# Optimization experiments

Hardware: AMD Instinct MI355X
Metric: run time of the kernel (lower is better)

## Reference

```python
import math
import jax, jax.numpy as jnp
from jax import lax

D_MODEL = 1024
BATCH = 8
SEQ = 2048
DEPTH = 1
DEC_BATCH = 32
DEC_SEQ = 1
PAST_LEN = 16384
PAGE_SIZE = 128

PLE_DIM = 256
GDN_HEADS = 8
GDN_DK = 64
GDN_DV = 64
GDN_WIDTH = GDN_HEADS * GDN_DV
GDN_QK_DIM = GDN_HEADS * GDN_DK
CONV_WIDTH = 4
CONV_DIM = 2 * GDN_QK_DIM + GDN_WIDTH
GDN_CHUNK = 64
MLA_HEADS = 8
MLA_NOPE = 64
MLA_ROPE = 32
MLA_VDIM = 64
MLA_QK = MLA_NOPE + MLA_ROPE
MLA_WIDTH = MLA_HEADS * MLA_VDIM
Q_LORA = 384
KV_LORA = 256
ROPE_THETA = 10000.0
ATTN_SCALE = MLA_QK ** -0.5
Q_BLOCK = 128
MIX_WIDTH = GDN_WIDTH + MLA_WIDTH
D_FF = -(-8 * D_MODEL // (3 * 256)) * 256
IN_SPLITS = (CONV_DIM, CONV_DIM + GDN_HEADS, CONV_DIM + 2 * GDN_HEADS,
             CONV_DIM + 2 * GDN_HEADS + GDN_WIDTH,
             CONV_DIM + 2 * GDN_HEADS + GDN_WIDTH + Q_LORA)
IN_DIM = IN_SPLITS[-1] + KV_LORA + MLA_ROPE
EPS = 1e-6


def rmsnorm(x, g):
    xf = x.astype(jnp.float32)
    y = xf * lax.rsqrt(jnp.mean(xf * xf, axis=-1, keepdims=True) + EPS)
    return (y * g.astype(jnp.float32)).astype(x.dtype)


def l2norm(x):
    xf = x.astype(jnp.float32)
    return xf * lax.rsqrt(jnp.sum(xf * xf, axis=-1, keepdims=True) + EPS)


def rope_tables(pos):
    half = MLA_ROPE // 2
    inv_freq = ROPE_THETA ** (-jnp.arange(half, dtype=jnp.float32) / half)
    ang = pos.astype(jnp.float32)[:, None] * inv_freq[None, :]
    return jnp.cos(ang), jnp.sin(ang)


def apply_rope(x, cos, sin):
    extra = x.ndim - 3
    c = cos.reshape(cos.shape[:1] + (1,) * extra + cos.shape[1:])
    s = sin.reshape(sin.shape[:1] + (1,) * extra + sin.shape[1:])
    xf = x.astype(jnp.float32)
    half = MLA_ROPE // 2
    x1, x2 = xf[..., :half], xf[..., half:]
    return jnp.concatenate([x1 * c - x2 * s, x1 * s + x2 * c], axis=-1).astype(x.dtype)


def split_in(z):
    return jnp.split(z, list(IN_SPLITS), axis=-1)


def causal_conv(ext, w):
    s = ext.shape[1] - (CONV_WIDTH - 1)
    y = ext[:, 0:s] * w[0]
    for j in range(1, CONV_WIDTH):
        y = y + ext[:, j:j + s] * w[j]
    return jax.nn.silu(y)


def gdn_prep(conv_out, a, b, a_log, dt_bias):
    bsz, s, _ = conv_out.shape
    q = l2norm(conv_out[..., :GDN_QK_DIM].reshape(bsz, s, GDN_HEADS, GDN_DK)) * (GDN_DK ** -0.5)
    k = l2norm(conv_out[..., GDN_QK_DIM:2 * GDN_QK_DIM].reshape(bsz, s, GDN_HEADS, GDN_DK))
    v = conv_out[..., 2 * GDN_QK_DIM:].reshape(bsz, s, GDN_HEADS, GDN_DV).astype(jnp.float32)
    g = -jnp.exp(a_log.astype(jnp.float32)) * jax.nn.softplus(a.astype(jnp.float32) + dt_bias.astype(jnp.float32))
    beta = jax.nn.sigmoid(b.astype(jnp.float32))
    return q, k, v, g, beta


def gdn_chunked(q, k, v, g, beta):
    bsz, s, h, dk = k.shape
    dv = v.shape[-1]
    c = GDN_CHUNK
    n = s // c

    def to_chunks(t):
        return jnp.moveaxis(t.reshape((bsz, n, c, h) + t.shape[3:]), 3, 1)

    q, k, v, g, beta = [to_chunks(t) for t in (q, k, v, g, beta)]
    gc = jnp.cumsum(g, axis=-1)
    tril = jnp.tril(jnp.ones((c, c), bool))
    strict = jnp.tril(jnp.ones((c, c), bool), -1)
    decay = jnp.exp(jnp.where(tril, gc[..., :, None] - gc[..., None, :], -jnp.inf))
    kb = k * beta[..., None]
    vb = v * beta[..., None]
    a_mat = jnp.where(strict, jnp.einsum('bhncd,bhnsd->bhncs', kb, k) * decay, 0.0)
    eye = jnp.eye(c, dtype=jnp.float32)
    t_inv = lax.linalg.triangular_solve(a_mat + eye, jnp.broadcast_to(eye, a_mat.shape), left_side=True, lower=True)
    u = t_inv @ vb
    w = t_inv @ (kb * jnp.exp(gc)[..., None])
    qk = jnp.einsum('bhncd,bhnsd->bhncs', q, k) * decay
    xs = tuple(jnp.moveaxis(t, 2, 0) for t in (q, k, u, w, gc, qk))

    def step(state, inp):
        q_c, k_c, u_c, w_c, g_c, qk_c = inp
        v_new = u_c - jnp.einsum('bhcd,bhde->bhce', w_c, state)
        o = jnp.einsum('bhcd,bhde->bhce', q_c * jnp.exp(g_c)[..., None], state) + jnp.einsum('bhcs,bhse->bhce', qk_c, v_new)
        g_last = g_c[..., -1]
        state = state * jnp.exp(g_last)[..., None, None] + jnp.einsum(
            'bhcd,bhce->bhde', k_c * jnp.exp(g_last[..., None] - g_c)[..., None], v_new)
        return state, o

    s0 = jnp.zeros((bsz, h, dk, dv), jnp.float32)
    s_fin, o = lax.scan(step, s0, xs)
    o = jnp.moveaxis(o, 0, 2).reshape(bsz, h, s, dv).transpose(0, 2, 1, 3)
    return o, s_fin


def gdn_recurrent(q, k, v, g, beta, s0):
    xs = tuple(jnp.moveaxis(t, 1, 0) for t in (q, k, v, g, beta))

    def step(state, inp):
        q_t, k_t, v_t, g_t, b_t = inp
        state = state * jnp.exp(g_t)[..., None, None]
        delta = (v_t - jnp.einsum('bhd,bhde->bhe', k_t, state)) * b_t[..., None]
        state = state + jnp.einsum('bhd,bhe->bhde', k_t, delta)
        return state, jnp.einsum('bhd,bhde->bhe', q_t, state)

    s_fin, o = lax.scan(step, s0.astype(jnp.float32), xs)
    return jnp.moveaxis(o, 0, 1), s_fin


def gdn_output(o, z, g_out):
    bsz, s = o.shape[:2]
    gate = jax.nn.silu(z.astype(jnp.float32).reshape(bsz, s, GDN_HEADS, GDN_DV))
    return (rmsnorm(o, g_out) * gate).reshape(bsz, s, GDN_WIDTH)


def mla_project(qa, kva, cos, sin, g_q_a, w_q_b, g_q_nope, g_q_rope, g_kv_a, g_k_rope):
    bsz, s = qa.shape[:2]
    q = (rmsnorm(qa, g_q_a) @ w_q_b).reshape(bsz, s, MLA_HEADS, MLA_QK)
    q_nope = rmsnorm(q[..., :MLA_NOPE], g_q_nope)
    q_rope = apply_rope(rmsnorm(q[..., MLA_NOPE:], g_q_rope), cos, sin)
    c_kv = rmsnorm(kva[..., :KV_LORA], g_kv_a)
    k_rope = apply_rope(rmsnorm(kva[..., KV_LORA:], g_k_rope), cos, sin)
    return q_nope, q_rope, c_kv, k_rope


def mla_expand(c_kv, w_kv_b, g_k_nope):
    kv = (c_kv @ w_kv_b).reshape(c_kv.shape[:-1] + (MLA_HEADS, MLA_NOPE + MLA_VDIM))
    return rmsnorm(kv[..., :MLA_NOPE], g_k_nope), kv[..., MLA_NOPE:]


def mla_prompt_attention(q_nope, q_rope, k_nope, k_rope, v):
    bsz, s, h, _ = q_nope.shape
    nb = s // Q_BLOCK
    qn = jnp.moveaxis(q_nope.reshape(bsz, nb, Q_BLOCK, h, MLA_NOPE), 1, 0)
    qr = jnp.moveaxis(q_rope.reshape(bsz, nb, Q_BLOCK, h, MLA_ROPE), 1, 0)
    key_pos = jnp.arange(s)
    kn = k_nope.astype(jnp.float32)
    kr = k_rope.astype(jnp.float32)
    vf = v.astype(jnp.float32)

    def block(args):
        qn_b, qr_b, i = args
        sc = (jnp.einsum('bqhd,bkhd->bhqk', qn_b.astype(jnp.float32), kn)
              + jnp.einsum('bqhd,bkd->bhqk', qr_b.astype(jnp.float32), kr)) * ATTN_SCALE
        qpos = i * Q_BLOCK + jnp.arange(Q_BLOCK)
        sc = jnp.where(qpos[:, None] >= key_pos[None, :], sc, -jnp.inf)
        p = jax.nn.softmax(sc, axis=-1)
        return jnp.einsum('bhqk,bkhd->bqhd', p, vf)

    o = lax.map(block, (qn, qr, jnp.arange(nb)))
    return jnp.moveaxis(o, 0, 1).reshape(bsz, s, h * MLA_VDIM)


def mla_sample_attention(q_nope, q_rope, ckv_new, kr_new, ckv_pool, kr_pool, page_table, w_kv_b, g_k_nope):
    bsz, t, h, _ = q_nope.shape
    qn = q_nope.astype(jnp.float32)
    qr = q_rope.astype(jnp.float32)

    def scores(k_nope, k_rope):
        return (jnp.einsum('bqhd,bkhd->bhqk', qn, k_nope.astype(jnp.float32))
                + jnp.einsum('bqhd,bkd->bhqk', qr, k_rope.astype(jnp.float32))) * ATTN_SCALE

    kn, vv = mla_expand(ckv_new, w_kv_b, g_k_nope)
    causal = jnp.tril(jnp.ones((t, t), bool))
    sc = jnp.where(causal, scores(kn, kr_new), -jnp.inf)
    m = sc.max(axis=-1)
    p = jnp.exp(sc - m[..., None])
    l = p.sum(axis=-1)
    acc = jnp.einsum('bhqk,bkhd->bhqd', p, vv.astype(jnp.float32))

    def page_step(carry, pages):
        m, l, acc = carry
        kn_p, v_p = mla_expand(ckv_pool[pages], w_kv_b, g_k_nope)
        sc_p = scores(kn_p, kr_pool[pages])
        m_new = jnp.maximum(m, sc_p.max(axis=-1))
        alpha = jnp.exp(m - m_new)
        p_p = jnp.exp(sc_p - m_new[..., None])
        l = l * alpha + p_p.sum(axis=-1)
        acc = acc * alpha[..., None] + jnp.einsum('bhqk,bkhd->bhqd', p_p, v_p.astype(jnp.float32))
        return (m_new, l, acc), None

    (m, l, acc), _ = lax.scan(page_step, (m, l, acc), page_table.T)
    o = acc / l[..., None]
    return o.transpose(0, 2, 1, 3).reshape(bsz, t, h * MLA_VDIM)


def layer_tail(h, o_mix, p, w_o, g_ffn, w_ffn_gate, w_ffn_up, w_ffn_down, g_ple, w_ple_gate, w_ple_proj):
    h = h + o_mix.astype(h.dtype) @ w_o
    u = rmsnorm(h, g_ffn)
    h = h + (jax.nn.silu(u @ w_ffn_gate) * (u @ w_ffn_up)) @ w_ffn_down
    gate = jax.nn.sigmoid(rmsnorm(h, g_ple) @ w_ple_gate)
    return h + (p.astype(h.dtype) @ w_ple_proj) * gate


def setup_inputs(seed: int = 0) -> dict:
    key = jax.random.key(seed)
    k = jax.random.split(key, 32)

    def nrm(i, shape, scale):
        return jax.random.normal(k[i], shape, jnp.float32) * scale

    def gain(i, n):
        return 1.0 + 0.02 * jax.random.normal(k[i], (DEPTH, n), jnp.float32)

    n_pages = PAST_LEN // PAGE_SIZE
    n_used = DEC_BATCH * n_pages
    n_phys = n_used + (n_used + 3) // 4
    page_table = jax.random.permutation(k[6], n_phys)[:n_used].reshape(DEC_BATCH, n_pages).astype(jnp.int32)
    a_log = jnp.log(jax.random.uniform(k[12], (DEPTH, GDN_HEADS), jnp.float32, 1.0, 16.0))
    dt = jnp.exp(jax.random.uniform(k[13], (DEPTH, GDN_HEADS), jnp.float32, math.log(1e-3), math.log(1e-1)))
    dt_bias = dt + jnp.log(-jnp.expm1(-dt))
# ... rest of the reference not shown
```

## Files before the change

### kernel.hip

```cpp
#include <hip/hip_runtime.h>
#include <stdint.h>
#include <cstdio>
#include <hip/hip_cooperative_groups.h>
namespace cg = cooperative_groups;


__device__ __forceinline__ int otid();
#define PG8_TID() otid()
namespace pg8 {
#define PG8_LAS __attribute__((address_space(3)))
typedef unsigned short bf16_t;
typedef short bf16x8 __attribute__((ext_vector_type(8)));
typedef float f32x4 __attribute__((ext_vector_type(4)));
typedef unsigned u32x4 __attribute__((ext_vector_type(4)));
constexpr int BM = 256, BK = 64, HALF = 128, HTB = HALF * BK * 2  , STAGE_BYTES = 8 * HTB, NXCD = 8, WGM = 8;

__host__ __device__ __forceinline__ int lds_byte(int r, int c) { const int st = (r >> 4) * 2 + (c >> 5), rr = r & 15, cc = c & 31, ob = rr * 64 + cc * 2; return st * 1024 + (ob ^ (((ob >> 9) & 1) << 5)); }
__host__ __device__ __forceinline__ void stage_rc(int b, int& R, int& C) { const int st = b / 1024, sb = b % 1024, swz = sb ^ (((sb >> 9) & 1) << 5); R = (st >> 1) * 16 + swz / 64; C = (st & 1) * 32 + (swz % 64) / 2; }
__host__ __device__ __forceinline__ int perm32(int rho) { const int n = rho >> 4, i = rho & 15; return 8 * (i >> 2) + 4 * n + (i & 3); }

struct Unit { int pm, pn; };
struct Gemm { const bf16_t* A; const bf16_t* Bt; int M, N, K; };

struct StaticOrder {
// ... 646 lines not shown
        {
            const int bsm = run - NPT / 8, row = NPT + bsm;
            bf16x8 w0[3], w1[3], w2[3], wcur[3];
#pragma unroll
            for (int c3 = 0; c3 < 3; ++c3) {
                const float* sp = a.state_conv + (size_t)bsm * 3 * 1536 + 512 * c3 + 8 * lane;
                float* cso = a.out + O_CSS + (size_t)bsm * 3 * 1536 + 512 * c3 + 8 * lane;
                float t0_[8], t1_[8], t2_[8], tc_[8];
#pragma unroll
                for (int e = 0; e < 8; ++e) { t0_[e] = sp[e]; t1_[e] = sp[1536 + e]; t2_[e] = sp[2 * 1536 + e]; }
                wcur[c3] = *(const bf16x8*)(a.Z() + (size_t)row * ZW + 512 * c3 + 8 * lane); bf8_to_f32(wcur[c3], tc_);
#pragma unroll
                for (int e = 0; e < 8; ++e) { cso[e] = t1_[e]; cso[1536 + e] = t2_[e]; cso[2 * 1536 + e] = tc_[e]; }
                w0[c3] = f32_to_bf8(t0_); w1[c3] = f32_to_bf8(t1_); w2[c3] = f32_to_bf8(t2_);
            }
            post_in_token(a, row, lane, wcs, w0, w1, w2, wcur, pin_load(a, row, lane), gn);
        }
    }
}

__device__ __forceinline__ void post_q_item(const MK& a, int idx, int lane) {
    const int row = idx >> 3, h = idx & 7;
    const float* q = a.Q() + (size_t)row * 768 + h * 96;
    float* o = a.qh() + ((size_t)row * 8 + h) * 96;
    const float v = q[lane];
    const float ss = wave_sum(v * v);
    o[lane] = v * rsqrtf(ss * (1.f / 64.f) + EPSV) * a.g_q_nope[lane];
    const float r = lane < 32 ? q[64 + lane] : 0.f;
    const float s2 = wave_sum(r * r);
    const float xn = lane < 32 ? r * rsqrtf(s2 * (1.f / 32.f) + EPSV) * a.g_q_rope[lane] : 0.f;
    const float other = __shfl_xor(xn, 16);
    const int i = lane & 15;
    const float* tb = a.ropecs() + (size_t)(row >= NPT ? 2048 : (row & 2047)) * 32;
    const float cs = tb[i], sn = tb[16 + i];
    const float ov = lane < 16 ? xn * cs - other * sn : other * sn + xn * cs;
    if (lane < 32) o[64 + lane] = ov;
}
__device__ __forceinline__ void post_kv_item(const MK& a, int idx, int lane) {
    const int row = idx >> 3, h = idx & 7;
    const float v = a.KV()[(size_t)row * 1024 + h * 128 + lane];
    const float ss = wave_sum(v * v);
    const float kn = v * rsqrtf(ss * (1.f / 64.f) + EPSV) * a.g_k_nope[lane];
    a.kh()[((size_t)row * 8 + h) * 64 + lane] = kn;
}

typedef float f32x16 __attribute__((ext_vector_type(16)));
typedef short s16x4 __attribute__((ext_vector_type(4)));
#define KST 104
#define VST 72
#define ATT_BUF (64 * KST * 2 + 64 * VST * 2)
__device__ __forceinline__ int crow32(int r, int hi) { return (r & 3) + 8 * (r >> 2) + 4 * hi; }
__device__ __forceinline__ s16x4 tr_read(const bf16_t* p) { return __builtin_bit_cast(s16x4, __builtin_amdgcn_ds_read_tr16_b64_v4i16((LAS s16x4*)(LAS void*)(unsigned)(size_t)p)); }
__device__ __forceinline__ bf16x8 pack8(const f32x16& x, int s) {
    u32x4 w; w.x = cvtpk(x[8 * s], x[8 * s + 1]); w.y = cvtpk(x[8 * s + 2], x[8 * s + 3]); w.z = cvtpk(x[8 * s + 4], x[8 * s + 5]); w.w = cvtpk(x[8 * s + 6], x[8 * s + 7]);
    return __builtin_bit_cast(bf16x8, w);
}
__device__ __forceinline__ void attn_block(const MK& a, int b, int h, int qb, char* smem) {
    const int tid = otid(), lane = tid & 63, wid = tid >> 6, r32 = lane & 31, hi = lane >> 5;
    const int qrow = qb * 256 + wid * 32 + r32;
    const int wq0 = qb * 256 + wid * 32;
    bf16x8 qf[6];
    {
        const float SCL = 0.14724445f;
        const bf16_t* Qg = a.qraw() + ((size_t)b * SEQ + qrow) * 768 + h * 96 + 8 * hi;
        float qv[6][8];
#pragma unroll
        for (int ds = 0; ds < 6; ++ds) bf8_to_f32(*(const bf16x8*)(Qg + 16 * ds), qv[ds]);
        float sn_ = 0.f, sr_ = 0.f;
#pragma unroll
        for (int j = 0; j < 8; ++j) { sn_ += qv[0][j] * qv[0][j] + qv[1][j] * qv[1][j] + qv[2][j] * qv[2][j] + qv[3][j] * qv[3][j]; sr_ += qv[4][j] * qv[4][j] + qv[5][j] * qv[5][j]; }
        sn_ = add_x32(sn_); sr_ = add_x32(sr_);
        const float rsn = rsqrtf(sn_ * (1.f / 64.f) + EPSV) * SCL, rsr = rsqrtf(sr_ * (1.f / 32.f) + EPSV);
#pragma unroll
        for (int ds = 0; ds < 4; ++ds) {
            float o[8];
#pragma unroll
            for (int j = 0; j < 8; ++j) o[j] = qv[ds][j] * rsn * a.g_q_nope[16 * ds + 8 * hi + j];
            qf[ds] = f32_to_bf8(o);
        }
        const float* tb = a.ropecs() + (size_t)qrow * 32 + 8 * hi;
        float o4[8], o5[8];
#pragma unroll
        for (int j = 0; j < 8; ++j) {
            const float x1 = qv[4][j] * rsr * a.g_q_rope[8 * hi + j], x2 = qv[5][j] * rsr * a.g_q_rope[16 + 8 * hi + j], cs = tb[j], sn = tb[16 + j];
            o4[j] = (x1 * cs - x2 * sn) * SCL; o5[j] = (x1 * sn + x2 * cs) * SCL;
        }
        qf[4] = f32_to_bf8(o4); qf[5] = f32_to_bf8(o5);
    }
    f32x16 o0, o1;
#pragma unroll
    for (int r = 0; r < 16; ++r) { o0[r] = 0.f; o1[r] = 0.f; }
    float m = 0.f, l = 0.f;
    f32x16 negm;
#pragma unroll
    for (int r = 0; r < 16; ++r) negm[r] = 0.f;
    const int nt = qb * 4 + 4;
    const int vr = tid >> 3, vc = tid & 7, rr_ = (tid >> 2) & 63, rc = tid & 3;
    const bf16_t* KVg = a.kvraw() + (size_t)b * SEQ * 1024 + h * 128 + (size_t)vr * 1024 + vc * 8;
    const bf16_t* KRg = a.krb() + (size_t)b * SEQ * 32 + (size_t)rr_ * 32 + rc * 8;
    float gk[8];
#pragma unroll
    for (int j = 0; j < 8; ++j) gk[j] = a.g_k_nope[8 * vc + j];
    bf16x8 kr0, kr1, vr0;
#define ATT_LOAD(tt) do { kr0 = *(const bf16x8*)(KVg + (size_t)(tt) * 64 * 1024); vr0 = *(const bf16x8*)(KVg + (size_t)(tt) * 64 * 1024 + 64); if (tid < 256) kr1 = *(const bf16x8*)(KRg + (size_t)(tt) * 64 * 32); } while (0)
#define ATT_STORE(buf) do { bf16_t* Ks_ = (bf16_t*)(smem + (buf) * ATT_BUF); bf16_t* Vs_ = Ks_ + 64 * KST; \
        float x_[8]; bf8_to_f32(kr0, x_); float ss_ = 0.f; _Pragma("unroll") for (int j = 0; j < 8; ++j) ss_ += x_[j] * x_[j]; \
        ss_ = sum8(ss_); const float rs_ = rsqrtf(ss_ * (1.f / 64.f) + EPSV); \
        _Pragma("unroll") for (int j = 0; j < 8; ++j) x_[j] *= rs_ * gk[j]; \
        *(bf16x8*)(Ks_ + vr * KST + vc * 8) = f32_to_bf8(x_); *(bf16x8*)(Vs_ + vr * VST + vc * 8) = vr0; \
        if (tid < 256) *(bf16x8*)(Ks_ + rr_ * KST + 64 + rc * 8) = kr1; } while (0)
    ATT_LOAD(0);
    __syncthreads();
    ATT_STORE(0);
    __syncthreads();
    const int i16 = lane & 15, qq = i16 >> 2, pp = i16 & 3, g1 = (lane >> 4) & 1;
    for (int t = 0; t < nt; ++t) {
        const bf16_t* Ks = (const bf16_t*)(smem + (t & 1) * ATT_BUF); const bf16_t* Vs = Ks + 64 * KST;
        if (t + 1 < nt) ATT_LOAD(t + 1);
        if (64 * t <= wq0 + 31) {
            f32x16 p0, p1;
#pragma unroll
            for (int ds = 0; ds < 6; ++ds) {
                const bf16x8 k0 = *(const bf16x8*)(Ks + r32 * KST + 16 * ds + 8 * hi);
                const bf16x8 k1 = *(const bf16x8*)(Ks + (32 + r32) * KST + 16 * ds + 8 * hi);
                if (ds == 0) { p0 = __builtin_amdgcn_mfma_f32_32x32x16_bf16(k0, qf[ds], negm, 0, 0, 0); p1 = __builtin_amdgcn_mfma_f32_32x32x16_bf16(k1, qf[ds], negm, 0, 0, 0); }
                else { p0 = __builtin_amdgcn_mfma_f32_32x32x16_bf16(k0, qf[ds], p0, 0, 0, 0); p1 = __builtin_amdgcn_mfma_f32_32x32x16_bf16(k1, qf[ds], p1, 0, 0, 0); }
            }
            if (64 * t + 63 > wq0) {
#pragma unroll
                for (int r = 0; r < 16; ++r) { const int kv = 64 * t + crow32(r, hi); if (kv > qrow) p0[r] = -INFINITY; if (kv + 32 > qrow) p1[r] = -INFINITY; }
            }
            float mx = fmaxf(p0[0], p1[0]);
#pragma unroll
            for (int r = 1; r < 16; ++r) mx = fmaxf(mx, fmaxf(p0[r], p1[r]));
            mx = max_x32(mx);
            const float delta = t == 0 ? mx : fmaxf(mx, 0.f);
            if (__any(delta != 0.f)) {
                m += delta;
                const float f = t == 0 ? 1.f : __builtin_amdgcn_exp2f(-delta);
#pragma unroll
                for (int r = 0; r < 16; ++r) { p0[r] -= delta; p1[r] -= delta; negm[r] = -m; o0[r] *= f; o1[r] *= f; }
                l *= f;
            }
            float rs = 0.f;
#pragma unroll
            for (int r = 0; r < 16; ++r) { p0[r] = __builtin_amdgcn_exp2f(p0[r]); p1[r] = __builtin_amdgcn_exp2f(p1[r]); rs += p0[r] + p1[r]; }
            l += rs;
            bf16x8 pf[4];
            pf[0] = pack8(p0, 0); pf[1] = pack8(p0, 1); pf[2] = pack8(p1, 0); pf[3] = pack8(p1, 1);
#pragma unroll
            for (int ks = 0; ks < 4; ++ks) {
                const bf16_t* vb0 = Vs + (16 * ks + 4 * hi + qq) * VST + 16 * g1 + 4 * pp;
                const s16x4 a0 = tr_read(vb0), a1 = tr_read(vb0 + 8 * VST);
                const s16x4 c0 = tr_read(vb0 + 32), c1 = tr_read(vb0 + 8 * VST + 32);
                const bf16x8 va = __builtin_shufflevector(a0, a1, 0, 1, 2, 3, 4, 5, 6, 7);
                const bf16x8 vc_ = __builtin_shufflevector(c0, c1, 0, 1, 2, 3, 4, 5, 6, 7);
                o0 = __builtin_amdgcn_mfma_f32_32x32x16_bf16(va, pf[ks], o0, 0, 0, 0);
                o1 = __builtin_amdgcn_mfma_f32_32x32x16_bf16(vc_, pf[ks], o1, 0, 0, 0);
            }
        }
        if (t + 1 < nt) ATT_STORE((t + 1) & 1);
        __syncthreads();
    }
    l = add_x32(l);
    const float il = 1.f / l;
    bf16_t* op = a.omix() + ((size_t)b * SEQ + qrow) * 1024 + 512 + h * 64;
#pragma unroll
    for (int g = 0; g < 4; ++g) {
        uint2 w0, w1;
        w0.x = pk2bf(o0[4 * g] * il, o0[4 * g + 1] * il); w0.y = pk2bf(o0[4 * g + 2] * il, o0[4 * g + 3] * il);
        w1.x = pk2bf(o1[4 * g] * il, o1[4 * g + 1] * il); w1.y = pk2bf(o1[4 * g + 2] * il, o1[4 * g + 3] * il);
        *(uint2*)(op + 8 * g + 4 * hi) = w0;
        *(uint2*)(op + 32 + 8 * g + 4 * hi) = w1;
    }
#undef ATT_LOAD
#undef ATT_STORE
}

__device__ __forceinline__ void gdn_unit(const MK& a, int b, int h, int dvg, const float* s0, float* sout, int row0, int T, int lane, char* wsm) {
    float (*sq)[64] = (float (*)[64])wsm;
    float (*sk)[64] = (float (*)[64])(wsm + 4096);
    float (*sv)[8] = (float (*)[8])(wsm + 8192);
    float* sg = (float*)(wsm + 8704);
    float* sb = (float*)(wsm + 8768);
    const int e = lane & 7, ko = lane >> 3, col = dvg * 8 + e;
    float S[8];
#pragma unroll
    for (int d = 0; d < 8; ++d) S[d] = s0 ? s0[(((size_t)b * 8 + h) * 64 + ko * 8 + d) * 64 + col] : 0.f;
    const size_t rbase = (size_t)row0 + (size_t)b * T;
    float pq[16], pk[16], pv0, pv1, pgb;
    {
        const int nt = T < 16 ? T : 16;
#pragma unroll
        for (int j = 0; j < 16; ++j) { const bool ok = j < nt; const size_t r = rbase + (ok ? j : 0); pq[j] = ok ? bf2f(a.qkv()[r * 1536 + h * 64 + lane]) : 0.f; pk[j] = ok ? bf2f(a.qkv()[r * 1536 + 512 + h * 64 + lane]) : 0.f; }
        { const int j0 = lane >> 3, j1 = j0 + 8; pv0 = j0 < nt ? bf2f(a.qkv()[(rbase + j0) * 1536 + 1024 + h * 64 + dvg * 8 + (lane & 7)]) : 0.f; pv1 = j1 < nt ? bf2f(a.qkv()[(rbase + j1) * 1536 + 1024 + h * 64 + dvg * 8 + (lane & 7)]) : 0.f; }
        { const int j = lane & 15; pgb = j < nt ? (lane < 16 ? a.gg()[(rbase + j) * 8 + h] : a.bb()[(rbase + j) * 8 + h]) : 0.f; }
    }
    for (int t0 = 0; t0 < T; t0 += 16) {
        const int nt = (T - t0) < 16 ? (T - t0) : 16;
        WSYNC();
#pragma unroll
        for (int j = 0; j < 16; ++j) { sq[j][lane] = pq[j]; sk[j][lane] = pk[j]; }
        sv[lane >> 3][lane & 7] = pv0; sv[(lane >> 3) + 8][lane & 7] = pv1;
        if (lane < 16) sg[lane] = expf(pgb); else if (lane < 32) sb[lane - 16] = pgb;
        WSYNC();
        if (t0 + 16 < T) {
            const size_t rb = rbase + t0 + 16;
#pragma unroll
            for (int j = 0; j < 16; ++j) { pq[j] = bf2f(a.qkv()[(rb + j) * 1536 + h * 64 + lane]); pk[j] = bf2f(a.qkv()[(rb + j) * 1536 + 512 + h * 64 + lane]); }
            pv0 = bf2f(a.qkv()[(rb + (lane >> 3)) * 1536 + 1024 + h * 64 + dvg * 8 + (lane & 7)]); pv1 = bf2f(a.qkv()[(rb + (lane >> 3) + 8) * 1536 + 1024 + h * 64 + dvg * 8 + (lane & 7)]);
            pgb = lane < 16 ? a.gg()[(rb + (lane & 15)) * 8 + h] : a.bb()[(rb + (lane & 15)) * 8 + h];
        }
        for (int j = 0; j < nt; ++j) {
            const float dec = sg[j], be = sb[j], v = sv[j][e];
            const float4 k0 = *(const float4*)&sk[j][ko * 8], k1 = *(const float4*)&sk[j][ko * 8 + 4];
            const float4 q0 = *(const float4*)&sq[j][ko * 8], q1 = *(const float4*)&sq[j][ko * 8 + 4];
            const float kk[8] = {k0.x, k0.y, k0.z, k0.w, k1.x, k1.y, k1.z, k1.w};
            const float qq[8] = {q0.x, q0.y, q0.z, q0.w, q1.x, q1.y, q1.z, q1.w};
            float ks = 0.f;
#pragma unroll
            for (int d = 0; d < 8; ++d) { S[d] *= dec; ks += kk[d] * S[d]; }
            ks += __shfl_xor(ks, 8); ks += __shfl_xor(ks, 16); ks += __shfl_xor(ks, 32);
            const float delta = (v - ks) * be;
            float ov = 0.f;
#pragma unroll
            for (int d = 0; d < 8; ++d) { S[d] += kk[d] * delta; ov += qq[d] * S[d]; }
            ov += __shfl_xor(ov, 8); ov += __shfl_xor(ov, 16); ov += __shfl_xor(ov, 32);
            if (ko == 0) a.goraw()[(rbase + t0 + j) * 512 + h * 64 + col] = ov;
        }
    }
#pragma unroll
    for (int d = 0; d < 8; ++d) sout[(((size_t)b * 8 + h) * 64 + ko * 8 + d) * 64 + col] = S[d];
}
__device__ __forceinline__ int pi_pos(int k) { return (k & 32) + 8 * ((k >> 2) & 3) + 4 * ((k >> 4) & 1) + (k & 3); }
#define GDN_WLDS 17408
__device__ __forceinline__ void gdn_prep_unit(const MK& a, int u, int lane_in, char* wsm) {
    int lane = lane_in; asm volatile("" : "+v"(lane));
    const int bh = u >> 5, n = u & 31, b = bh >> 3, h = bh & 7, i16 = lane & 15, q4 = lane >> 4;
    const size_t row0 = (size_t)b * SEQ + n * 64;
    float* AT = (float*)wsm; float* GC = (float*)(wsm + 16384); float* BT = GC + 64;
    const bf16_t* qbase = a.qkv() + row0 * 1536 + h * 64; const bf16_t* kbase = qbase + 512; const bf16_t* vbase = qbase + 1024;
    float g = a.gg()[(row0 + lane) * 8 + h];
    const float be_l = a.bb()[(row0 + lane) * 8 + h];
#pragma unroll
    for (int o = 1; o < 64; o <<= 1) { const float t = __shfl_up(g, o); if (lane >= o) g += t; }
    WSYNC();
    GC[lane] = g; BT[lane] = be_l;
    WSYNC();
    const float gl = GC[63];
    float* EG = BT + 64; float* ED = EG + 64;
    EG[lane] = expf(g); ED[lane] = expf(gl - g);
    WSYNC();
    bf16x8 kf[4][2], qf[4][2];
#pragma unroll
    for (int mt = 0; mt < 4; ++mt)
#pragma unroll
        for (int ks = 0; ks < 2; ++ks) {
            const int off = (16 * mt + i16) * 1536 + 32 * ks + 8 * q4;
            kf[mt][ks] = *(const bf16x8*)(kbase + off); qf[mt][ks] = *(const bf16x8*)(qbase + off);
        }
    bf16_t* QKg = a.gQK() + (size_t)u * 4096;
#pragma unroll
    for (int mt = 0; mt < 4; ++mt)
#pragma unroll
        for (int nt = 0; nt < 4; ++nt) {
            const int j = 16 * nt + i16, pj = 32 * (nt >> 1) + 8 * (i16 >> 2) + 4 * (nt & 1) + (i16 & 3);
            if (nt <= mt) {
                f32x4 d1 = {0.f, 0.f, 0.f, 0.f}, d2 = {0.f, 0.f, 0.f, 0.f};
#pragma unroll
                for (int ks = 0; ks < 2; ++ks) {
                    d1 = __builtin_amdgcn_mfma_f32_16x16x32_bf16(kf[mt][ks], kf[nt][ks], d1, 0, 0, 0);
                    d2 = __builtin_amdgcn_mfma_f32_16x16x32_bf16(qf[mt][ks], kf[nt][ks], d2, 0, 0, 0);
                }
                const float gcj = GC[j];
#pragma unroll
                for (int r = 0; r < 4; ++r) {
                    const int i = 16 * mt + 4 * q4 + r;
                    const float dec = __builtin_amdgcn_exp2f(1.44269504f * (GC[i] - gcj));
                    AT[i * 64 + j] = (i > j) ? BT[i] * d1[r] * dec : 0.f;
                    QKg[i * 64 + (((pj >> 3) ^ (i & 7)) << 3) + (pj & 7)] = f2bf((i >= j) ? d2[r] * dec : 0.f);
                }
            } else {
#pragma unroll
                for (int r = 0; r < 4; ++r) { const int i = 16 * mt + 4 * q4 + r; QKg[i * 64 + (((pj >> 3) ^ (i & 7)) << 3) + (pj & 7)] = 0; }
            }
        }
    {
        bf16_t* Qgg = a.gQg() + (size_t)u * 4096;
#pragma unroll
        for (int mt = 0; mt < 4; ++mt) {
            const int i = 16 * mt + i16; const float e = EG[i];
#pragma unroll
            for (int ks = 0; ks < 2; ++ks) {
                float x[8]; bf8_to_f32(qf[mt][ks], x);
                uint2 w0, w1; w0.x = cvtpk(x[0] * e, x[1] * e); w0.y = cvtpk(x[2] * e, x[3] * e); w1.x = cvtpk(x[4] * e, x[5] * e); w1.y = cvtpk(x[6] * e, x[7] * e);
                const int p0 = 32 * ks + 16 * (q4 & 1) + 4 * (q4 >> 1);
                *(uint2*)(Qgg + i * 64 + (((p0 >> 3) ^ (i & 7)) << 3) + (p0 & 7)) = w0; *(uint2*)(Qgg + i * 64 + ((((p0 >> 3) + 1) ^ (i & 7)) << 3) + (p0 & 7)) = w1;
            }
        }
    }
    WSYNC();
    __builtin_amdgcn_sched_barrier(0);
    {
        float U[64];
#pragma unroll
        for (int i = 0; i < 64; ++i) { U[i] = bf2f(vbase[i * 1536 + lane]) * BT[i]; }
#pragma unroll
        for (int i = 1; i < 64; ++i) {
            float su = 0.f;
#pragma unroll
            for (int j4 = 0; j4 < i; j4 += 4) {
                const float4 av = *(const float4*)(AT + i * 64 + j4);
                su += av.x * U[j4];
                if (j4 + 1 < i) su += av.y * U[j4 + 1];
                if (j4 + 2 < i) su += av.z * U[j4 + 2];
                if (j4 + 3 < i) su += av.w * U[j4 + 3];
            }
            U[i] -= su;
            __builtin_amdgcn_sched_barrier(0);
        }
        float* UTg = a.gUT() + ((size_t)u * 64 + lane) * 64;
#pragma unroll
        for (int i = 0; i < 64; i += 4) *(float4*)(UTg + 4 * ((i >> 2) ^ (lane & 15))) = (float4){U[i], U[i + 1], U[i + 2], U[i + 3]};
    }
    asm volatile("" ::: "memory");
    __builtin_amdgcn_sched_barrier(0);
    {
        float W[64];
#pragma unroll
        for (int i = 0; i < 64; ++i) { W[i] = bf2f(kbase[i * 1536 + lane]); }
        bf16_t* Kdg = a.gKd() + ((size_t)u * 64 + lane) * 64;
#pragma unroll
        for (int pc = 0; pc < 8; ++pc) {
            float t[8];
#pragma unroll
            for (int jj = 0; jj < 8; ++jj) { const int j = 32 * (pc >> 2) + 16 * (jj >> 2) + 4 * (pc & 3) + (jj & 3); t[jj] = W[j] * ED[j]; }
            u32x4 w; w.x = cvtpk(t[0], t[1]); w.y = cvtpk(t[2], t[3]); w.z = cvtpk(t[4], t[5]); w.w = cvtpk(t[6], t[7]);
            *(u32x4*)(Kdg + 8 * (pc ^ (lane & 7))) = w;
        }
#pragma unroll
        for (int i = 0; i < 64; ++i) W[i] *= BT[i] * EG[i];
#pragma unroll
        for (int i = 1; i < 64; ++i) {
            float sw = 0.f;
#pragma unroll
            for (int j4 = 0; j4 < i; j4 += 4) {
                const float4 av = *(const float4*)(AT + i * 64 + j4);
                sw += av.x * W[j4];
                if (j4 + 1 < i) sw += av.y * W[j4 + 1];
                if (j4 + 2 < i) sw += av.z * W[j4 + 2];
                if (j4 + 3 < i) sw += av.w * W[j4 + 3];
            }
            W[i] -= sw;
            __builtin_amdgcn_sched_barrier(0);
        }
        bf16_t* Wng = a.gWn() + (size_t)u * 4096; const int pp = pi_pos(lane);
#pragma unroll
        for (int i = 0; i < 64; ++i) Wng[i * 64 + (((pp >> 3) ^ (i & 7)) << 3) + (pp & 7)] = f2bf(-W[i]);
    }
    if (lane == 0) a.ggam()[u] = expf(gl);
}
__device__ __forceinline__ bf16x8 pack_acc2(const f32x4& x, const f32x4& y) {
    u32x4 w; w.x = cvtpk(x[0], x[1]); w.y = cvtpk(x[2], x[3]); w.z = cvtpk(y[0], y[1]); w.w = cvtpk(y[2], y[3]);
    return __builtin_bit_cast(bf16x8, w);
}
#define G2_SLOT 49152
__device__ __forceinline__ void g2_issue(const MK& a, size_t u, int n, LAS unsigned char* lds, int lw, int lane) {
    LAS unsigned char* dst = lds + (n % 3) * G2_SLOT;
    const char* srcs[4] = {(const char*)(a.gWn() + u * 4096), (const char*)(a.gQg() + u * 4096), (const char*)(a.gQK() + u * 4096), (const char*)(a.gKd() + u * 4096)};
#pragma unroll
    for (int m = 0; m < 4; ++m)
#pragma unroll
        for (int i = 0; i < 2; ++i) { const int piece = 2 * lw + i;
            __builtin_amdgcn_global_load_lds((const unsigned*)(srcs[m] + piece * 1024 + lane * 16), (LAS unsigned*)(dst + m * 8192 + piece * 1024), 16, 0, 0); }
    const char* us = (const char*)(a.gUT() + u * 4096);
#pragma unroll
    for (int i = 0; i < 4; ++i) { const int piece = 4 * lw + i;
        __builtin_amdgcn_global_load_lds((const unsigned*)(us + piece * 1024 + lane * 16), (LAS unsigned*)(dst + 32768 + piece * 1024), 16, 0, 0); }
}
__device__ __forceinline__ void gdn_scan_block(const MK& a, int bh, LAS unsigned char* lds) {
    const int tid = otid(), lane = tid & 63, wid = __builtin_amdgcn_readfirstlane(tid >> 6), i16 = lane & 15, q4 = lane >> 4;
    const int b = bh >> 3, h = bh & 7, sl = wid & 3;
    const bool loader = wid >= 4;
    f32x4 S[4];
#pragma unroll
    for (int mt = 0; mt < 4; ++mt) S[mt] = (f32x4){0.f, 0.f, 0.f, 0.f};
    __syncthreads();
    if (loader) { g2_issue(a, (size_t)bh * 32, 0, lds, wid - 4, lane); g2_issue(a, (size_t)bh * 32 + 1, 1, lds, wid - 4, lane); }
    for (int n = 0; n < 32; ++n) {
        if (loader) { if (n < 31) asm volatile("s_waitcnt vmcnt(12)" ::: "memory"); else asm volatile("s_waitcnt vmcnt(0)" ::: "memory"); }
        asm volatile("s_waitcnt lgkmcnt(0)" ::: "memory"); __builtin_amdgcn_s_barrier(); asm volatile("" ::: "memory");
        if (loader) { if (n + 2 < 32) g2_issue(a, (size_t)bh * 32 + n + 2, n + 2, lds, wid - 4, lane); }
        else {
            const LAS unsigned char* sb = lds + (n % 3) * G2_SLOT;
            const float gam = a.ggam()[(size_t)bh * 32 + n];
            bf16x8 Sb[2]; Sb[0] = pack_acc2(S[0], S[1]); Sb[1] = pack_acc2(S[2], S[3]);
            f32x4 Vn[4];
#pragma unroll
            for (int mt = 0; mt < 4; ++mt) Vn[mt] = *(const LAS f32x4*)(sb + 32768 + (16 * sl + i16) * 256 + 16 * ((4 * mt + q4) ^ i16));
#pragma unroll
            for (int mt = 0; mt < 4; ++mt)
#pragma unroll
                for (int ks = 0; ks < 2; ++ks) Vn[mt] = __builtin_amdgcn_mfma_f32_16x16x32_bf16(*(const LAS bf16x8*)(sb + (16 * mt + i16) * 128 + 16 * ((4 * ks + q4) ^ (i16 & 7))), Sb[ks], Vn[mt], 0, 0, 0);
            bf16x8 Vb[2]; Vb[0] = pack_acc2(Vn[0], Vn[1]); Vb[1] = pack_acc2(Vn[2], Vn[3]);
            f32x4 O[4];
#pragma unroll
            for (int mt = 0; mt < 4; ++mt) {
                O[mt] = (f32x4){0.f, 0.f, 0.f, 0.f};
#pragma unroll
                for (int ks = 0; ks < 2; ++ks) {
                    const int fo = (16 * mt + i16) * 128 + 16 * ((4 * ks + q4) ^ (i16 & 7));
                    O[mt] = __builtin_amdgcn_mfma_f32_16x16x32_bf16(*(const LAS bf16x8*)(sb + 8192 + fo), Sb[ks], O[mt], 0, 0, 0);
                    O[mt] = __builtin_amdgcn_mfma_f32_16x16x32_bf16(*(const LAS bf16x8*)(sb + 16384 + fo), Vb[ks], O[mt], 0, 0, 0);
                }
            }
#pragma unroll
            for (int mt = 0; mt < 4; ++mt) {
                S[mt] = S[mt] * gam;
#pragma unroll
                for (int ks = 0; ks < 2; ++ks) S[mt] = __builtin_amdgcn_mfma_f32_16x16x32_bf16(*(const LAS bf16x8*)(sb + 24576 + (16 * mt + i16) * 128 + 16 * ((4 * ks + q4) ^ (i16 & 7))), Vb[ks], S[mt], 0, 0, 0);
            }
            float* og = a.goraw() + ((size_t)b * SEQ + n * 64 + 4 * q4) * 512 + h * 64 + 16 * sl + i16;
#pragma unroll
            for (int mt = 0; mt < 4; ++mt)
#pragma unroll
                for (int r = 0; r < 4; ++r) og[(size_t)(16 * mt + r) * 512] = O[mt][r];
        }
    }
    if (!loader) {
        float* so = a.out + O_GSP + ((size_t)bh * 64 + 4 * q4) * 64 + 16 * sl + i16;
#pragma unroll
        for (int mt = 0; mt < 4; ++mt)
#pragma unroll
            for (int r = 0; r < 4; ++r) so[(size_t)(16 * mt + r) * 64] = S[mt][r];
    }
    __syncthreads();
}
__device__ __forceinline__ void gdn_out_token(const MK& a, int row, int lane) {
    const float* op = a.goraw() + (size_t)row * 512 + 8 * lane;
    const float4 x0 = *(const float4*)op, x1 = *(const float4*)(op + 4);
    float o[8] = {x0.x, x0.y, x0.z, x0.w, x1.x, x1.y, x1.z, x1.w}, zg[8];
    bf8_to_f32(*(const bf16x8*)(a.Z() + (size_t)row * ZW + OFF_Z + 8 * lane), zg);
    float ss = 0.f;
#pragma unroll
    for (int e = 0; e < 8; ++e) ss += o[e] * o[e];
    ss = sum8(ss);
    const float rs = rsqrtf(ss * (1.f / 64.f) + EPSV);
    const float4 g0 = *(const float4*)(a.g_gdn_out + 8 * (lane & 7)), g1 = *(const float4*)(a.g_gdn_out + 8 * (lane & 7) + 4);
    const float gg_[8] = {g0.x, g0.y, g0.z, g0.w, g1.x, g1.y, g1.z, g1.w};
#pragma unroll
    for (int e = 0; e < 8; ++e) o[e] = o[e] * rs * gg_[e] * zg[e] * fast_sigmoid(zg[e]);
    *(bf16x8*)(a.omix() + (size_t)row * 1024 + 8 * lane) = f32_to_bf8(o);
}

#define SSLOT 32768
#define TL_OFF (3 * SSLOT)
#define CST 264
#define KR_OFF (TL_OFF + 2 * 32 * CST * 2)
#define WQ_OFF (KR_OFF + 4 * 4096)
#define QR_OFF (WQ_OFF + 2048)
#define PG_OFF (QR_OFF + 1024)
#define PT_OFF (PG_OFF + 64)
#define AL_OFF (PT_OFF + 1024)
#define SAMP_LDS_END (AL_OFF + 64)
__device__ __forceinline__ void samp_issue(const MK& a, int g, LAS unsigned char* lds, int wid, int lane) {
    const int phys = __builtin_amdgcn_readfirstlane(((const LAS int*)(lds + PG_OFF))[g >> 2]);
    const int tok0 = (g & 3) * 32 + 4 * wid;
    const float* cs = a.cache_ckv + ((size_t)phys * 128 + tok0) * 256 + lane * 4;
#pragma unroll
    for (int i = 0; i < 4; ++i) __builtin_amdgcn_global_load_lds((const unsigned*)(cs + i * 256), (LAS unsigned*)(lds + (g % 3) * SSLOT + (4 * wid + i) * 1024), 16, 0, 0);
    if (wid < 4) { const int tl = lane >> 3, cg = (lane & 7) ^ (((tl >> 1) & 1) | ((wid & 1) << 2));
        __builtin_amdgcn_global_load_lds((const unsigned*)(a.cache_krope + ((size_t)phys * 128 + (g & 3) * 32 + 8 * wid + tl) * 32 + cg * 4), (LAS unsigned*)(lds + KR_OFF + (g & 3) * 4096 + wid * 1024), 16, 0, 0); }
}
typedef unsigned u32x2 __attribute__((ext_vector_type(2)));
__device__ __forceinline__ void samp_convert(int g, LAS unsigned char* lds, int tid) {
    const int st = tid >> 4, l16 = tid & 15;
    const LAS float* src = (const LAS float*)(lds + (g % 3) * SSLOT) + st * 256 + 4 * l16;
    LAS bf16_t* dst = (LAS bf16_t*)(lds + TL_OFF + (g & 1) * 32 * CST * 2) + st * CST + 4 * l16;
    f32x4 x[4];
#pragma unroll
    for (int k = 0; k < 4; ++k) x[k] = *(const LAS f32x4*)(src + 64 * k);
#pragma unroll
    for (int k = 0; k < 4; ++k) { u32x2 w; w.x = cvtpk(x[k][0], x[k][1]); w.y = cvtpk(x[k][2], x[k][3]); *(LAS u32x2*)(dst + 64 * k) = w; }
}
#define SAMP_WAITV(n5, n4) do { if (h < 4) asm volatile("s_waitcnt vmcnt(" #n5 ")" ::: "memory"); else asm volatile("s_waitcnt vmcnt(" #n4 ")" ::: "memory"); } while (0)
#define SAMP_BAR() do { asm volatile("s_waitcnt lgkmcnt(0)" ::: "memory"); __builtin_amdgcn_s_barrier(); asm volatile("" ::: "memory"); } while (0)
__device__ __forceinline__ void samp_attn_unit(const MK& a, int u, char* smem, LAS unsigned char* lds) {
    const int tid = otid(), lane = tid & 63, h = __builtin_amdgcn_readfirstlane(tid >> 6), i16 = lane & 15, q4 = lane >> 4;
    const int b = u >> 3, sp = u & 7;
    float* WQ = (float*)(smem + WQ_OFF);
    float* QR = (float*)(smem + QR_OFF);
    int* PG = (int*)(smem + PG_OFF);
    const float SCL = 0.14724445f;
    post_q_item(a, (NPT + b) * 8 + h, lane);
    __syncthreads();
    {
        const int h_ = tid >> 6, l_ = tid & 63, q4_ = l_ >> 4, idx = l_ & 15, d = 16 * (idx >> 2) + 4 * q4_ + (idx & 3);
        WQ[tid] = a.g_k_nope[d] * a.qh()[((size_t)(NPT + b) * 8 + h_) * 96 + d] * SCL;
        if (tid < 256) QR[tid] = a.qh()[((size_t)(NPT + b) * 8 + (tid >> 5)) * 96 + 64 + (tid & 31)] * SCL;
        if (tid < 16) PG[tid] = a.page_table[b * NPAGES + sp * 16 + tid];
    }
    bf16x8 wf[4][8];
#pragma unroll
    for (int mt = 0; mt < 4; ++mt)
#pragma unroll
        for (int ks = 0; ks < 8; ++ks) wf[mt][ks] = *(const bf16x8*)(a.WknT() + (size_t)(h * 64 + 16 * mt + i16) * 256 + 32 * ks + 8 * q4);
#pragma unroll
    for (int mt = 0; mt < 4; ++mt)
#pragma unroll
        for (int ks = 0; ks < 8; ++ks) asm volatile("" : "+v"(wf[mt][ks]));
    __syncthreads();
    samp_issue(a, 0, lds, h, lane); samp_issue(a, 1, lds, h, lane); samp_issue(a, 2, lds, h, lane);
    SAMP_WAITV(10, 8);
    SAMP_BAR();
    samp_convert(0, lds, tid);
    const LAS float* QRl = (const LAS float*)(lds + QR_OFF) + h * 32 + 8 * q4;
    const LAS float* WQl = (const LAS float*)(lds + WQ_OFF) + (h * 4 + q4) * 16;
    f32x4 wqr[4], qrr[2];
#pragma unroll
    for (int mt = 0; mt < 4; ++mt) wqr[mt] = *(const LAS f32x4*)(WQl + 4 * mt);
    qrr[0] = *(const LAS f32x4*)QRl; qrr[1] = *(const LAS f32x4*)(QRl + 4);
    float m = -INFINITY, lsum = 0.f;
    f32x4 latv[2]; latv[0] = (f32x4){0.f, 0.f, 0.f, 0.f}; latv[1] = (f32x4){0.f, 0.f, 0.f, 0.f};
    for (int g = 0; g < 64; ++g) {
        SAMP_BAR();
        if (g + 3 < 64) samp_issue(a, g + 3, lds, h, lane);
        const LAS bf16_t* Tl = (const LAS bf16_t*)(lds + TL_OFF + (g & 1) * 32 * CST * 2); const LAS float* KR = (const LAS float*)(lds + KR_OFF + (g & 3) * 4096);
        float scv;
        {
            float ssp[2], dotp[2], rdp[2];
            f32x4 acc[2][4];
#pragma unroll
            for (int hf = 0; hf < 2; ++hf)
#pragma unroll
                for (int mt = 0; mt < 4; ++mt) acc[hf][mt] = (f32x4){0.f, 0.f, 0.f, 0.f};
            const LAS bf16_t* cp0 = Tl + i16 * CST + 8 * q4; const LAS bf16_t* cp1 = cp0 + 16 * CST;
            bf16x8 c0 = *(const LAS bf16x8*)cp0, c1 = *(const LAS bf16x8*)cp1;
#pragma unroll
            for (int ks = 0; ks < 8; ++ks) {
                bf16x8 n0 = c0, n1 = c1;
                if (ks < 7) { n0 = *(const LAS bf16x8*)(cp0 + 32 * (ks + 1)); n1 = *(const LAS bf16x8*)(cp1 + 32 * (ks + 1)); }
#pragma unroll
                for (int mt = 0; mt < 4; ++mt) { acc[0][mt] = __builtin_amdgcn_mfma_f32_16x16x32_bf16(wf[mt][ks], c0, acc[0][mt], 0, 0, 0); acc[1][mt] = __builtin_amdgcn_mfma_f32_16x16x32_bf16(wf[mt][ks], c1, acc[1][mt], 0, 0, 0); }
                c0 = n0; c1 = n1;
            }
#pragma unroll
            for (int hf = 0; hf < 2; ++hf) {
                f32x2_t ss2 = {0.f, 0.f}, dot2 = {0.f, 0.f}, rd2 = {0.f, 0.f};
#pragma unroll
                for (int mt = 0; mt < 4; ++mt) {
                    const f32x4 wq = wqr[mt];
                    const f32x4 av = acc[hf][mt];
                    const f32x2_t lo = __builtin_shufflevector(av, av, 0, 1), hi = __builtin_shufflevector(av, av, 2, 3);
                    ss2 = __builtin_elementwise_fma(lo, lo, ss2); ss2 = __builtin_elementwise_fma(hi, hi, ss2);
                    dot2 = __builtin_elementwise_fma(lo, __builtin_shufflevector(wq, wq, 0, 1), dot2); dot2 = __builtin_elementwise_fma(hi, __builtin_shufflevector(wq, wq, 2, 3), dot2);
                }
                {
                    const int kc = (2 * q4) ^ ((i16 >> 1) & 5);
                    const LAS float* kp = KR + (16 * hf + i16) * 32;
                    const f32x4 k0 = *(const LAS f32x4*)(kp + 4 * kc), k1 = *(const LAS f32x4*)(kp + 4 * (kc ^ 1)), q0 = qrr[0], q1 = qrr[1];
                    rd2 = __builtin_elementwise_fma(__builtin_shufflevector(k0, k0, 0, 1), __builtin_shufflevector(q0, q0, 0, 1), rd2); rd2 = __builtin_elementwise_fma(__builtin_shufflevector(k0, k0, 2, 3), __builtin_shufflevector(q0, q0, 2, 3), rd2);
                    rd2 = __builtin_elementwise_fma(__builtin_shufflevector(k1, k1, 0, 1), __builtin_shufflevector(q1, q1, 0, 1), rd2); rd2 = __builtin_elementwise_fma(__builtin_shufflevector(k1, k1, 2, 3), __builtin_shufflevector(q1, q1, 2, 3), rd2);
                }
                ssp[hf] = ss2[0] + ss2[1]; dotp[hf] = dot2[0] + dot2[1]; rdp[hf] = rd2[0] + rd2[1];
            }
            const auto s1 = __builtin_amdgcn_permlane16_swap(__float_as_uint(ssp[0]), __float_as_uint(ssp[1]), false, false);
            const auto s2 = __builtin_amdgcn_permlane16_swap(__float_as_uint(dotp[0]), __float_as_uint(dotp[1]), false, false);
            const auto s3 = __builtin_amdgcn_permlane16_swap(__float_as_uint(rdp[0]), __float_as_uint(rdp[1]), false, false);
            const float u1 = __uint_as_float(s1[0]) + __uint_as_float(s1[1]), u2 = __uint_as_float(s2[0]) + __uint_as_float(s2[1]), u3 = __uint_as_float(s3[0]) + __uint_as_float(s3[1]);
            const auto t1 = __builtin_amdgcn_permlane32_swap(__float_as_uint(u1), __float_as_uint(u2), false, false);
            const float t = __uint_as_float(t1[0]) + __uint_as_float(t1[1]);
            const auto t2 = __builtin_amdgcn_permlane32_swap(__float_as_uint(t), __float_as_uint(t), false, false);
            const float ssv = __uint_as_float(t2[0]), dotv = __uint_as_float(t2[1]);
            const float rdv = add_x32(u3);
            scv = dotv * rsqrtf(ssv * (1.f / 64.f) + EPSV) + rdv;
        }
        float gm = max16(scv);
        { const auto r = __builtin_amdgcn_permlane16_swap(__float_as_uint(gm), __float_as_uint(gm), false, false); gm = fmaxf(__uint_as_float(r[0]), __uint_as_float(r[1])); }
        const float mn = fmaxf(m, gm);
        const float alpha = __builtin_amdgcn_exp2f(m - mn), pv = __builtin_amdgcn_exp2f(scv - mn);
        m = mn;
        lsum = lsum * alpha + pv;
        if (q4 < 2) { ((LAS float*)(lds + PT_OFF))[h * 32 + lane] = pv; if (lane == 0) ((LAS float*)(lds + AL_OFF))[h] = alpha; }
        if (g <= 60) SAMP_WAITV(10, 8); else if (g == 61) SAMP_WAITV(5, 4); else SAMP_WAITV(0, 0);
        SAMP_BAR();
        {
            u32x4 pw = {0u, 0u, 0u, 0u};
            if (i16 < 8) { const f32x4 pa = *(const LAS f32x4*)(lds + PT_OFF + (i16 * 32 + 8 * q4) * 4), pb_ = *(const LAS f32x4*)(lds + PT_OFF + (i16 * 32 + 8 * q4 + 4) * 4);
                pw.x = cvtpk(pa[0], pa[1]); pw.y = cvtpk(pa[2], pa[3]); pw.z = cvtpk(pb_[0], pb_[1]); pw.w = cvtpk(pb_[2], pb_[3]); }
            const bf16x8 pfr = __builtin_bit_cast(bf16x8, pw);
            const f32x4 al = *(const LAS f32x4*)(lds + AL_OFF + (q4 & 1) * 16);
            const unsigned tb0 = (unsigned)(size_t)((const LAS bf16_t*)(lds + TL_OFF + (g & 1) * 32 * CST * 2) + (8 * q4 + (i16 >> 2)) * CST + 32 * h + 4 * (i16 & 3));
            s16x4 c0[2], c1[2];
            static_assert(4 * CST * 2 == 2112, "tr offsets");
            asm volatile("ds_read_b64_tr_b16 %0, %4\n\tds_read_b64_tr_b16 %1, %4 offset:2112\n\tds_read_b64_tr_b16 %2, %4 offset:32\n\tds_read_b64_tr_b16 %3, %4 offset:2144\n\ts_waitcnt lgkmcnt(0)"
                         : "=&v"(c0[0]), "=&v"(c1[0]), "=&v"(c0[1]), "=&v"(c1[1]) : "v"(tb0) : "memory");
#pragma unroll
            for (int nt = 0; nt < 2; ++nt) {
                const bf16x8 cfr = __builtin_shufflevector(c0[nt], c1[nt], 0, 1, 2, 3, 4, 5, 6, 7);
                latv[nt] = latv[nt] * al;
                latv[nt] = __builtin_amdgcn_mfma_f32_16x16x32_bf16(pfr, cfr, latv[nt], 0, 0, 0);
            }
        }
        if (g + 1 < 64) samp_convert(g + 1, lds, tid);
    }
    lsum = add_x16(sum16(lsum));
    if (lane == 0) { float* o = a.part() + ((size_t)u * 8 + h) * 260; o[0] = m * 0.69314718f; o[1] = lsum; }
    if (q4 < 2) {
#pragma unroll
        for (int nt = 0; nt < 2; ++nt)
#pragma unroll
            for (int r = 0; r < 4; ++r) a.part()[((size_t)u * 8 + 4 * q4 + r) * 260 + 4 + 32 * h + 16 * nt + i16] = latv[nt][r];
    }
}
__device__ __forceinline__ void samp_comb_unit(const MK& a, int u, char* smem) {
    float* slat = (float*)smem; float* red = slat + 256;
    const int b = u >> 3, h = u & 7, tid = otid(), lane = tid & 63, wid = tid >> 6;
    const size_t row = NPT + b;
    const float* q = a.qh() + (row * 8 + h) * 96;
    float sp = q[lane] * a.kh()[(row * 8 + h) * 64 + lane];
    if (lane < 32) sp += q[64 + lane] * a.krf()[row * 32 + lane];
    const float s_self = wave_sum(sp) * 0.10206207261596577f;
    float pm[8], m = s_self;
#pragma unroll
    for (int s = 0; s < 8; ++s) { pm[s] = a.part()[((size_t)(b * 8 + s) * 8 + h) * 260]; m = fmaxf(m, pm[s]); }
    const float pself = __expf(s_self - m);
    float l = pself, lat = 0.f;
    __syncthreads();
#pragma unroll
    for (int s = 0; s < 8; ++s) {
        const float* p = a.part() + ((size_t)(b * 8 + s) * 8 + h) * 260;
        const float w = __expf(pm[s] - m);
        l += p[1] * w; if (tid < 256) lat += p[4 + tid] * w;
    }
    if (tid < 256) slat[tid] = lat;
    __syncthreads();
    {
        const float* wv = a.w_kv_b + (size_t)(32 * wid) * 1024 + h * 128 + 64 + lane;
        float o = 0.f;
#pragma unroll 8
        for (int c = 0; c < 32; ++c) o += slat[32 * wid + c] * wv[(size_t)c * 1024];
        red[wid * 64 + lane] = o;
    }
    __syncthreads();
    if (tid < 64) {
        float o = pself * a.KV()[row * 1024 + h * 128 + 64 + tid];
#pragma unroll
        for (int w = 0; w < 8; ++w) o += red[w * 64 + tid];
        a.omix()[row * 1024 + 512 + h * 64 + tid] = f2bf(o / l);
    }
}

#define XB_TMO      128
#define XB_XCNT(j)  (256  + 64 * (j))
#define XB_XSUB(j)  (1280 + 64 * (j))
#define XB_XGEN(j)  (2304 + 64 * (j))
#define XB_TOP      3328
#define XB_TOPGEN   3392
#define XCD_BAR_WORDS 3456
#define XB_SPIN_CAP (1u << 18)

// ... 233 lines not shown
```

Before: 1.039 ms.

## Replace scalar triangular solve with blocked inverse and fp32 MFMA substitution

The per-lane 64-step forward substitution for the chunked delta-rule U and W solves is replaced by a blocked scheme. Each wave first inverts its 16x16 diagonal block of the unit-lower-triangular matrix in place in LDS. It then runs block forward substitution with fp32 16x16x4 MFMA instructions, which cuts the long serial dependency chain of scalar FMAs. The cost is an extra LDS write and sync pass for the inverted blocks, more registers for the 16 accumulator tiles, and possible small numeric differences from the changed summation order.

```diff
diff --git a/kernel.hip b/kernel.hip
--- a/kernel.hip
+++ b/kernel.hip
@@ -972,61 +972,100 @@
     WSYNC();
     __builtin_amdgcn_sched_barrier(0);
     {
-        float U[64];
-#pragma unroll
-        for (int i = 0; i < 64; ++i) { U[i] = bf2f(vbase[i * 1536 + lane]) * BT[i]; }
-#pragma unroll
-        for (int i = 1; i < 64; ++i) {
-            float su = 0.f;
-#pragma unroll
-            for (int j4 = 0; j4 < i; j4 += 4) {
-                const float4 av = *(const float4*)(AT + i * 64 + j4);
-                su += av.x * U[j4];
-                if (j4 + 1 < i) su += av.y * U[j4 + 1];
-                if (j4 + 2 < i) su += av.z * U[j4 + 2];
-                if (j4 + 3 < i) su += av.w * U[j4 + 3];
-            }
-            U[i] -= su;
+        const float* Nb = AT + (16 * q4) * 64 + 16 * q4;
+        float t[16];
+#pragma unroll
+        for (int r = 0; r < 16; ++r) t[r] = (r == i16) ? 1.f : 0.f;
+#pragma unroll
+        for (int r = 1; r < 16; ++r) {
+            float sacc = 0.f;
+#pragma unroll
+            for (int j4 = 0; j4 < r; j4 += 4) {
+                const float4 av = *(const float4*)(Nb + r * 64 + j4);
+                sacc += av.x * t[j4];
+                if (j4 + 1 < r) sacc += av.y * t[j4 + 1];
+                if (j4 + 2 < r) sacc += av.z * t[j4 + 2];
+                if (j4 + 3 < r) sacc += av.w * t[j4 + 3];
+            }
+            t[r] -= sacc;
+        }
+        WSYNC();
+#pragma unroll
+        for (int r = 0; r < 16; ++r) AT[(16 * q4 + r) * 64 + 16 * q4 + i16] = t[r];
+        WSYNC();
+    }
+    __builtin_amdgcn_sched_barrier(0);
+    {
+#pragma unroll
+        for (int pass = 0; pass < 2; ++pass) {
+            f32x4 Y[4][4];
+            const bf16_t* src = pass == 0 ? vbase : kbase;
+#pragma unroll
+            for (int bi = 0; bi < 4; ++bi)
+#pragma unroll
+                for (int nt = 0; nt < 4; ++nt)
+#pragma unroll
+                    for (int r = 0; r < 4; ++r) Y[bi][nt][r] = bf2f(src[(16 * bi + 4 * q4 + r) * 1536 + 16 * nt + i16]);
+            if (pass == 1) {
+#pragma unroll
+                for (int nt = 0; nt < 4; ++nt) {
+                    bf16_t* Kdg = a.gKd() + ((size_t)u * 64 + 16 * nt + i16) * 64;
+#pragma unroll
+                    for (int bi = 0; bi < 4; ++bi) {
+                        const float4 ed = *(const float4*)(ED + 16 * bi + 4 * q4);
+                        uint2 w; w.x = cvtpk(Y[bi][nt][0] * ed.x, Y[bi][nt][1] * ed.y); w.y = cvtpk(Y[bi][nt][2] * ed.z, Y[bi][nt][3] * ed.w);
+                        *(uint2*)(Kdg + 8 * ((4 * (bi >> 1) + q4) ^ (i16 & 7)) + 4 * (bi & 1)) = w;
+                    }
+                }
+            }
+#pragma unroll
+            for (int bi = 0; bi < 4; ++bi) {
+                const float4 btv = *(const float4*)(BT + 16 * bi + 4 * q4), egv = *(const float4*)(EG + 16 * bi + 4 * q4);
+                const f32x4 sc = pass == 0 ? (f32x4){btv.x, btv.y, btv.z, btv.w} : (f32x4){btv.x * egv.x, btv.y * egv.y, btv.z * egv.z, btv.w * egv.w};
+#pragma unroll
+                for (int nt = 0; nt < 4; ++nt) Y[bi][nt] = Y[bi][nt] * sc;
+            }
+#pragma unroll
+            for (int bi = 0; bi < 4; ++bi) {
+                f32x4 mfr[4];
+#pragma unroll
+                for (int bj = 0; bj <= bi; ++bj) { const f32x4 v = *(const f32x4*)(AT + (16 * bi + i16) * 64 + 16 * bj + 4 * q4); mfr[bj] = (bi == bj) ? v : -v; }
+#pragma unroll
+                for (int bj = 0; bj < bi; ++bj)
+#pragma unroll
+                    for (int s4 = 0; s4 < 4; ++s4)
+#pragma unroll
+                        for (int nt = 0; nt < 4; ++nt) Y[bi][nt] = __builtin_amdgcn_mfma_f32_16x16x4f32(mfr[bj][s4], Y[bj][nt][s4], Y[bi][nt], 0, 0, 0);
+                f32x4 X[4];
+#pragma unroll
+                for (int nt = 0; nt < 4; ++nt) X[nt] = (f32x4){0.f, 0.f, 0.f, 0.f};
+#pragma unroll
+                for (int s4 = 0; s4 < 4; ++s4)
+#pragma unroll
+                    for (int nt = 0; nt < 4; ++nt) X[nt] = __builtin_amdgcn_mfma_f32_16x16x4f32(mfr[bi][s4], Y[bi][nt][s4], X[nt], 0, 0, 0);
+#pragma unroll
+                for (int nt = 0; nt < 4; ++nt) Y[bi][nt] = X[nt];
+            }
+            if (pass == 0) {
+#pragma unroll
+                for (int nt = 0; nt < 4; ++nt) {
+                    float* UTg = a.gUT() + ((size_t)u * 64 + 16 * nt + i16) * 64;
+#pragma unroll
+                    for (int bi = 0; bi < 4; ++bi) *(float4*)(UTg + 4 * ((4 * bi + q4) ^ i16)) = (float4){Y[bi][nt][0], Y[bi][nt][1], Y[bi][nt][2], Y[bi][nt][3]};
+                }
+            } else {
+                bf16_t* Wng = a.gWn() + (size_t)u * 4096;
+#pragma unroll
+                for (int nt = 0; nt < 4; ++nt) {
+                    const int pp = pi_pos(16 * nt + i16);
+#pragma unroll
+                    for (int bi = 0; bi < 4; ++bi)
+#pragma unroll
+                        for (int r = 0; r < 4; ++r) { const int i = 16 * bi + 4 * q4 + r; Wng[i * 64 + (((pp >> 3) ^ (i & 7)) << 3) + (pp & 7)] = f2bf(-Y[bi][nt][r]); }
+                }
+            }
             __builtin_amdgcn_sched_barrier(0);
         }
-        float* UTg = a.gUT() + ((size_t)u * 64 + lane) * 64;
-#pragma unroll
-        for (int i = 0; i < 64; i += 4) *(float4*)(UTg + 4 * ((i >> 2) ^ (lane & 15))) = (float4){U[i], U[i + 1], U[i + 2], U[i + 3]};
-    }
-    asm volatile("" ::: "memory");
-    __builtin_amdgcn_sched_barrier(0);
-    {
-        float W[64];
-#pragma unroll
-        for (int i = 0; i < 64; ++i) { W[i] = bf2f(kbase[i * 1536 + lane]); }
-        bf16_t* Kdg = a.gKd() + ((size_t)u * 64 + lane) * 64;
-#pragma unroll
-        for (int pc = 0; pc < 8; ++pc) {
-            float t[8];
-#pragma unroll
-            for (int jj = 0; jj < 8; ++jj) { const int j = 32 * (pc >> 2) + 16 * (jj >> 2) + 4 * (pc & 3) + (jj & 3); t[jj] = W[j] * ED[j]; }
-            u32x4 w; w.x = cvtpk(t[0], t[1]); w.y = cvtpk(t[2], t[3]); w.z = cvtpk(t[4], t[5]); w.w = cvtpk(t[6], t[7]);
-            *(u32x4*)(Kdg + 8 * (pc ^ (lane & 7))) = w;
-        }
-#pragma unroll
-        for (int i = 0; i < 64; ++i) W[i] *= BT[i] * EG[i];
-#pragma unroll
-        for (int i = 1; i < 64; ++i) {
-            float sw = 0.f;
-#pragma unroll
-            for (int j4 = 0; j4 < i; j4 += 4) {
-                const float4 av = *(const float4*)(AT + i * 64 + j4);
-                sw += av.x * W[j4];
-                if (j4 + 1 < i) sw += av.y * W[j4 + 1];
-                if (j4 + 2 < i) sw += av.z * W[j4 + 2];
-                if (j4 + 3 < i) sw += av.w * W[j4 + 3];
-            }
-            W[i] -= sw;
-            __builtin_amdgcn_sched_barrier(0);
-        }
-        bf16_t* Wng = a.gWn() + (size_t)u * 4096; const int pp = pi_pos(lane);
-#pragma unroll
-        for (int i = 0; i < 64; ++i) Wng[i * 64 + (((pp >> 3) ^ (i & 7)) << 3) + (pp & 7)] = f2bf(-W[i]);
     }
     if (lane == 0) a.ggam()[u] = expf(gl);
 }
```

Result: no change. 1.023 ms (-1.6%).
